# Kernel tuning notes

Measured on AMD Instinct MI355X. Metric: run time of the kernel, lower is better.

The kernel has to match this reference:

```python
import math
import jax, jax.numpy as jnp
from jax import lax
import numpy as np

D_MODEL = 2048
BATCH = 4
SEQ = 4096
DEPTH = 4

HEAD_DIM = 128
BR_WIDTH = 1024
N_BRANCH = 3
ROPE_THETA = 500000.0
ROPE_DIM = HEAD_DIM // 4
Q_BLOCK = 128
EPS = 1e-6
NEG_INF = -1e30
FORCE_SCORE = 1e6

DIFF_HEADS = BR_WIDTH // (2 * HEAD_DIM)
DIFF_NORM_EPS = 1e-5
NSA_HEADS = BR_WIDTH // HEAD_DIM
NSA_GROUPS = 2
NSA_REP = NSA_HEADS // NSA_GROUPS
CMP_LEN = 32
CMP_STRIDE = 16
SLC_LEN = 64
SLC_TOPK = 16
WINDOW = 512
SLC_Q_CHUNK = 64
SB_HEADS = BR_WIDTH // HEAD_DIM

NSA_KV = NSA_GROUPS * HEAD_DIM
IN_SPLITS = (
    2 * DIFF_HEADS * HEAD_DIM, 2 * DIFF_HEADS * HEAD_DIM, BR_WIDTH, BR_WIDTH,
    BR_WIDTH, NSA_KV, NSA_KV, NSA_KV, NSA_KV, NSA_KV, NSA_KV, 3 * NSA_HEADS, BR_WIDTH,
    BR_WIDTH, BR_WIDTH, BR_WIDTH, BR_WIDTH,
    N_BRANCH * D_MODEL,
)
N_IN = sum(IN_SPLITS)


def rmsnorm(x, g, eps=EPS):
    xf = x.astype(jnp.float32)
    y = xf * lax.rsqrt(jnp.mean(xf * xf, axis=-1, keepdims=True) + eps)
    return (y * g.astype(jnp.float32)).astype(x.dtype)


def rope_tables(S):
    pos = jnp.arange(S, dtype=jnp.float32)
    inv = ROPE_THETA ** (-jnp.arange(0, ROPE_DIM, 2, dtype=jnp.float32) / ROPE_DIM)
    ang = pos[:, None] * inv[None, :]
    return jnp.cos(ang), jnp.sin(ang)


def partial_rope(x, cos, sin):
    half = ROPE_DIM // 2
    shape = (1, x.shape[1]) + (1,) * (x.ndim - 3) + (half,)
    cs = cos.reshape(shape).astype(x.dtype)
    sn = sin.reshape(shape).astype(x.dtype)
    x1, x2, xp = x[..., :half], x[..., half:ROPE_DIM], x[..., ROPE_DIM:]
    return jnp.concatenate([x1 * cs - x2 * sn, x2 * cs + x1 * sn, xp], axis=-1)


def diff_attention(q, k, v, lq1, lk1, lq2, lk2, norm_g, layer_idx):
    B, S, H = q.shape[0], q.shape[1], q.shape[2]
    nb = S // Q_BLOCK
    lam_init = 0.8 - 0.6 * math.exp(-0.3 * layer_idx)
    f32 = jnp.float32
    lam = (jnp.exp(jnp.sum(lq1.astype(f32) * lk1.astype(f32)))
           - jnp.exp(jnp.sum(lq2.astype(f32) * lk2.astype(f32))) + lam_init)
    scale = HEAD_DIM ** -0.5
    kpos = jnp.arange(S)
    qb = q.reshape(B, nb, Q_BLOCK, H, 2, HEAD_DIM).transpose(1, 0, 2, 3, 4, 5)

    def block(args):
        qblk, b = args
        s = jnp.einsum('bqhcd,bkhcd->bhcqk', qblk, k).astype(f32) * scale
        qpos = b * Q_BLOCK + jnp.arange(Q_BLOCK)
        s = jnp.where(kpos[None, :] <= qpos[:, None], s, NEG_INF)
        p = jax.nn.softmax(s, axis=-1)
        a = p[:, :, 0] - lam * p[:, :, 1]
        return jnp.einsum('bhqk,bkhe->bqhe', a.astype(v.dtype), v)

    o = lax.map(block, (qb, jnp.arange(nb)))
    o = o.transpose(1, 0, 2, 3, 4).reshape(B, S, H, 2 * HEAD_DIM)
    o = rmsnorm(o, norm_g, eps=DIFF_NORM_EPS) * (1.0 - lam_init)
    return o.reshape(B, S, H * 2 * HEAD_DIM)


def stick_breaking(q, k, v):
    B, S, H = q.shape[0], q.shape[1], q.shape[2]
    nb = S // Q_BLOCK
    scale = HEAD_DIM ** -0.5
    kpos = jnp.arange(S)
    qb = q.reshape(B, nb, Q_BLOCK, H, HEAD_DIM).transpose(1, 0, 2, 3, 4)

    def block(args):
        qblk, b = args
        z = jnp.einsum('bqhd,bkhd->bhqk', qblk, k).astype(jnp.float32) * scale
        qpos = b * Q_BLOCK + jnp.arange(Q_BLOCK)
        strict = kpos[None, :] < qpos[:, None]
        log_1m = jnp.where(strict, jax.nn.log_sigmoid(-z), 0.0)
        after = lax.cumsum(log_1m, axis=3, reverse=True) - log_1m
        a = jnp.where(strict, jnp.exp(jax.nn.log_sigmoid(z) + after), 0.0)
        return jnp.einsum('bhqk,bkhd->bqhd', a.astype(v.dtype), v)

    o = lax.map(block, (qb, jnp.arange(nb)))
    return o.transpose(1, 0, 2, 3, 4).reshape(B, S, H * HEAD_DIM)


def compress(x, pe, w1, w2):
    B, S, G, d = x.shape
    n_cmp = (S - CMP_LEN) // CMP_STRIDE + 1
    idx = CMP_STRIDE * jnp.arange(n_cmp)[:, None] + jnp.arange(CMP_LEN)[None, :]
    blk = x[:, idx] + pe[None, None, :, None, :]
    flat = blk.transpose(0, 1, 3, 2, 4).reshape(B, n_cmp, G, CMP_LEN * d)
    return jax.nn.silu(flat @ w1) @ w2


def nsa_attention(q, kc, vc, ks, vs, kw, vw, gate_logits, pe_k, w1_k, w2_k, pe_v, w1_v, w2_v):
    B, S = q.shape[0], q.shape[1]
    G, R, d = NSA_GROUPS, NSA_REP, HEAD_DIM
    f32 = jnp.float32
    scale = d ** -0.5
    qg = q.reshape(B, S, G, R, d)
    t = jnp.arange(S)

    kcmp = compress(kc, pe_k, w1_k, w2_k)
    vcmp = compress(vc, pe_v, w1_v, w2_v)
    n_cmp = kcmp.shape[1]
    cend = CMP_STRIDE * jnp.arange(n_cmp) + CMP_LEN - 1
    cvalid = cend[None, :] <= t[:, None]
    s = jnp.einsum('btgrd,bngd->bgrtn', qg, kcmp).astype(f32) * scale
    p_cmp = jnp.where(cvalid, jax.nn.softmax(jnp.where(cvalid, s, NEG_INF), axis=-1), 0.0)
    o_cmp = jnp.einsum('bgrtn,bngd->btgrd', p_cmp.astype(vcmp.dtype), vcmp)

    n_slc = S // SLC_LEN
    cstart = CMP_STRIDE * jnp.arange(n_cmp)
    sstart = SLC_LEN * jnp.arange(n_slc)
    overlap = ((cstart[:, None] < sstart[None, :] + SLC_LEN)
               & (cstart[:, None] + CMP_LEN > sstart[None, :])).astype(f32)
    imp = jnp.einsum('bgrtn,nj->bgtj', p_cmp, overlap)
    jj = jnp.arange(n_slc)
    tblk = t // SLC_LEN
    forced = (jj[None, :] == tblk[:, None]) | (jj[None, :] == 0)
    imp = jnp.where(forced, FORCE_SCORE, imp)
    imp = jnp.where(jj[None, :] <= tblk[:, None], imp, NEG_INF)
    n_sel = min(SLC_TOPK, n_slc)
    top_val, top_idx = lax.top_k(imp, n_sel)
    sel_ok = top_val > 0.5 * NEG_INF

    ks_blk = ks.reshape(B, n_slc, SLC_LEN, G, d).transpose(0, 3, 1, 2, 4)
    vs_blk = vs.reshape(B, n_slc, SLC_LEN, G, d).transpose(0, 3, 1, 2, 4)
    C = SLC_Q_CHUNK
    nc = S // C
    q_ch = qg.reshape(B, nc, C, G, R, d).transpose(1, 0, 3, 4, 2, 5)
    i_ch = top_idx.reshape(B, G, nc, C, n_sel).transpose(2, 0, 1, 3, 4)
    ok_ch = sel_ok.reshape(B, G, nc, C, n_sel).transpose(2, 0, 1, 3, 4)
    bi = jnp.arange(B)[:, None, None, None]
    gi = jnp.arange(G)[None, :, None, None]

    def sel_block(args):
        qc, ic, okc, cb = args
        kg = ks_blk[bi, gi, ic]
        vg = vs_blk[bi, gi, ic]
        sc = jnp.einsum('bgrcd,bgcnld->bgrcnl', qc, kg).astype(f32) * scale
        tpos = cb * C + jnp.arange(C)
        kpos = ic[..., None] * SLC_LEN + jnp.arange(SLC_LEN)
        ok = okc[..., None] & (kpos <= tpos[None, None, :, None, None])
        sc = jnp.where(ok[:, :, None], sc, NEG_INF)
        p = jax.nn.softmax(sc.reshape(B, G, R, C, n_sel * SLC_LEN), axis=-1)
        p = p.reshape(B, G, R, C, n_sel, SLC_LEN)
        return jnp.einsum('bgrcnl,bgcnld->bgrcd', p.astype(vg.dtype), vg)

    o_slc = lax.map(sel_block, (q_ch, i_ch, ok_ch, jnp.arange(nc)))
    o_slc = o_slc.transpose(1, 0, 4, 2, 3, 5).reshape(B, S, G, R, d)

    nb = S // Q_BLOCK
    span = WINDOW + Q_BLOCK
    kp = jnp.pad(kw, ((0, 0), (WINDOW, 0), (0, 0), (0, 0)))
    vp = jnp.pad(vw, ((0, 0), (WINDOW, 0), (0, 0), (0, 0)))
    widx = Q_BLOCK * jnp.arange(nb)[:, None] + jnp.arange(span)[None, :]
    kb, vb = kp[:, widx], vp[:, widx]
    qb = qg.reshape(B, nb, Q_BLOCK, G, R, d)
    sw = jnp.einsum('bnqgrd,bnkgd->bgrnqk', qb, kb).astype(f32) * scale
    tpos = Q_BLOCK * jnp.arange(nb)[:, None] + jnp.arange(Q_BLOCK)[None, :]
    kpos = (widx - WINDOW)[:, None, :]
    wok = (kpos <= tpos[:, :, None]) & (kpos > tpos[:, :, None] - WINDOW) & (kpos >= 0)
    pw = jax.nn.softmax(jnp.where(wok, sw, NEG_INF), axis=-1)
    o_win = jnp.einsum('bgrnqk,bnkgd->bnqgrd', pw.astype(vb.dtype), vb).reshape(B, S, G, R, d)

    g = jax.nn.sigmoid(gate_logits.reshape(B, S, G, R, 3))
    o = g[..., 0:1] * o_cmp + g[..., 1:2] * o_slc + g[..., 2:3] * o_win
    return o.reshape(B, S, NSA_HEADS * d)


def setup_inputs(seed: int = 0) -> dict:
    key = jax.random.key(seed)
    ks = jax.random.split(key, 20)
    f32 = jnp.float32

    def nrm(k, shape, s):
        return jax.random.normal(k, shape, f32) * s

    D = D_MODEL
    return {
        "x": nrm(ks[0], (BATCH, SEQ, D), 1.0),
        "c": nrm(ks[1], (BATCH, D), 1.0),
        "norm_pre_g": 1.0 + nrm(ks[2], (DEPTH, D), 0.05),
        "norm_post_g": 1.0 + nrm(ks[3], (DEPTH, D), 0.05),
        "w_ada": nrm(ks[4], (DEPTH, D, 3 * D), 0.5 * D ** -0.5),
        "b_ada": nrm(ks[5], (DEPTH, 3 * D), 0.01),
        "w_in": nrm(ks[6], (DEPTH, D, N_IN), D ** -0.5),
        "lambda_q1": nrm(ks[7], (DEPTH, HEAD_DIM), 0.1),
        "lambda_k1": nrm(ks[8], (DEPTH, HEAD_DIM), 0.1),
        "lambda_q2": nrm(ks[9], (DEPTH, HEAD_DIM), 0.1),
        "lambda_k2": nrm(ks[10], (DEPTH, HEAD_DIM), 0.1),
        "diff_norm_g": 1.0 + nrm(ks[11], (DEPTH, 2 * HEAD_DIM), 0.05),
        "cmp_pe_k": nrm(ks[12], (DEPTH, CMP_LEN, HEAD_DIM), 0.02),
        "cmp_w1_k": nrm(ks[13], (DEPTH, CMP_LEN * HEAD_DIM, HEAD_DIM), (CMP_LEN * HEAD_DIM) ** -0.5),
        "cmp_w2_k": nrm(ks[14], (DEPTH, HEAD_DIM, HEAD_DIM), HEAD_DIM ** -0.5),
        "cmp_pe_v": nrm(ks[15], (DEPTH, CMP_LEN, HEAD_DIM), 0.02),
        "cmp_w1_v": nrm(ks[16], (DEPTH, CMP_LEN * HEAD_DIM, HEAD_DIM), (CMP_LEN * HEAD_DIM) ** -0.5),
        "cmp_w2_v": nrm(ks[17], (DEPTH, HEAD_DIM, HEAD_DIM), HEAD_DIM ** -0.5),
        "w_branch": nrm(ks[18], (DEPTH, N_BRANCH, BR_WIDTH, D), BR_WIDTH ** -0.5),
        "w_out": nrm(ks[19], (DEPTH, D, D), D ** -0.5),
    }


def reference(x, c, norm_pre_g, norm_post_g, w_ada, b_ada, w_in, lambda_q1, lambda_k1,
              lambda_q2, lambda_k2, diff_norm_g, cmp_pe_k, cmp_w1_k, cmp_w2_k,
              cmp_pe_v, cmp_w1_v, cmp_w2_v, w_branch, w_out):
    B, S, D = x.shape
    cos, sin = rope_tables(S)
    split_points = [int(v) for v in np.cumsum(IN_SPLITS)[:-1]]
    for l in range(DEPTH):
        mod = jax.nn.silu(c) @ w_ada[l] + b_ada[l]
        shift, scale, gate = jnp.split(mod, 3, axis=-1)
        h = rmsnorm(x, norm_pre_g[l]) * (1.0 + scale[:, None, :]) + shift[:, None, :]
        (a_q, a_k, a_v, a_z,
         n_q, n_kc, n_vc, n_ks, n_vs, n_kw, n_vw, n_g, n_z,
         sb_q, sb_k, sb_v, sb_z, m_g) = jnp.split(h @ w_in[l], split_points, axis=-1)

        a_q = partial_rope(a_q.reshape(B, S, DIFF_HEADS, 2, HEAD_DIM), cos, sin)
# ... rest of the reference not shown
```

## Files before the change

kernel.hip:

```cpp
#include <hip/hip_runtime.h>
#include <cstdio>
#include <cstdint>

#ifndef MK_ONE_LAUNCH
#define MK_ONE_LAUNCH 1
#endif
#ifndef PROBE_DUP_MASK
#define PROBE_DUP_MASK 0
#endif

namespace pg8 {
#define PG8_LAS __attribute__((address_space(3)))
typedef unsigned short bf16_t;
typedef short bf16x8 __attribute__((ext_vector_type(8)));
typedef float f32x4 __attribute__((ext_vector_type(4)));
typedef unsigned u32x4 __attribute__((ext_vector_type(4)));
constexpr int BM = 256, BK = 64, HALF = 128, HTB = HALF * BK * 2  , STAGE_BYTES = 8 * HTB, NXCD = 8, WGM = 8;

__host__ __device__ __forceinline__ int lds_byte(int r, int c) { const int st = (r >> 4) * 2 + (c >> 5), rr = r & 15, cc = c & 31, ob = rr * 64 + cc * 2; return st * 1024 + (ob ^ (((ob >> 9) & 1) << 5)); }
__host__ __device__ __forceinline__ void stage_rc(int b, int& R, int& C) { const int st = b / 1024, sb = b % 1024, swz = sb ^ (((sb >> 9) & 1) << 5); R = (st >> 1) * 16 + swz / 64; C = (st & 1) * 32 + (swz % 64) / 2; }
__host__ __device__ __forceinline__ int perm32(int rho) { const int n = rho >> 4, i = rho & 15; return 8 * (i >> 2) + 4 * n + (i & 3); }

struct Unit { int pm, pn; };
struct Gemm { const bf16_t* A; const bf16_t* Bt; int M, N, K; };
// ... 615 lines not shown
    const bool even = (NT & 1) == 0;
    if (even) { SBAR(); qkt<1, SK>(pB0, pB1, K_lds, r32, hi, S.qr, ACT(NT - 1)); SBAR(); }
    SLOAD_H(nxt.K, nxt.V, kbn); SBAR();
    { const unsigned qs_ = (unsigned)(wid * QBLK) * (LDP * 2u);
#pragma unroll
    for (int d0 = 0; d0 < 8; ++d0) S.qr[d0] = bload8(nxt.Q, qoff + d0 * 32, qs_); }
    SBAR();
    finishSM(pA0, pA1, alA, l_reg, pa0, pa1, pa2, pa3); SBAR();
    pv_tile<0, SK>(o, vb0, pa0, pa1, pa2, pa3, ACT(even ? NT - 2 : NT - 1));
    if (even) { MASKT(pB0, pB1, NT - 1); PSM(pB0, pB1, mnB, alB, NT - 1); __syncthreads(); RESC(alB);
        finishSM(pB0, pB1, alB, l_reg, pa0, pa1, pa2, pa3); SBAR(); pv_tile<1, SK>(o, vb0, pa0, pa1, pa2, pa3, ACT(NT - 1)); }
    SBAR(); SEAM_K0();
    if (hi == 0) li_l[r32] = l_reg; asm volatile("s_waitcnt lgkmcnt(0)" ::: "memory");
    float rli[16];
#pragma unroll
    for (int r = 0; r < 16; ++r) rli[r] = __builtin_amdgcn_rcpf(li_l[crow(r, hi)]);
    E(o, rli, cur, wid, r32, hi);
    __syncthreads();
#undef RESC
#undef KBASE
#undef ACT
#undef MASKT
#undef PSM
#undef SEAM_K0
#undef HALF_STEP
}


constexpr int OST_PITCH = 272, OST_WAVE = 32 * OST_PITCH, OST_BASE = 73728;
__device__ __forceinline__ void ost_put(char* scr, const f32x16* o, const float (&sc)[16], int r32, int hi) {
#pragma unroll
    for (int r = 0; r < 16; r += 2) {
        char* rp = scr + crow(r, hi) * OST_PITCH + r32 * 2;
#pragma unroll
        for (int d0 = 0; d0 < 4; ++d0) { const unsigned w = cvtpk(o[d0][r] * sc[r], o[d0][r + 1] * sc[r + 1]);
            *(unsigned short*)(rp + d0 * 64) = (unsigned short)w; *(unsigned short*)(rp + OST_PITCH + d0 * 64) = (unsigned short)(w >> 16); }
    }
}
__device__ __forceinline__ u32x4 ost_get(const char* scr, int q, int lane) { return *(const u32x4*)(scr + (q * 4 + (lane >> 4)) * OST_PITCH + (lane & 15) * 16); }

struct EpiAttnStore {
    bf16* O; int ldo; char* lds;
    __device__ __forceinline__ void operator()(const f32x16 (&o)[4], const float (&rli)[16], const BlockRef& cur, int wid, int r32, int hi) const {
        int lane = hi * 32 + r32; asm volatile("" : "+v"(lane));
        char* scr = lds + OST_BASE + wid * OST_WAVE;
        ost_put(scr, o, rli, r32, hi);
        char* Ow = (char*)(O + (size_t)(cur.row0 + wid * QBLK) * ldo + cur.aux);
        const unsigned loff = (unsigned)((lane >> 4) * ldo + (lane & 15) * 8) * 2u;
#pragma unroll
        for (int q = 0; q < 8; ++q) *(u32x4*)(Ow + (size_t)(q * 4 * ldo) * 2 + loff) = ost_get(scr, q, lane);
    }
};
struct EpiNsaCombine {
    const bf16* __restrict__ proj; const bf16* __restrict__ ocmp; const bf16* __restrict__ owin; bf16* __restrict__ ys; char* lds;
    __device__ __forceinline__ void operator()(const f32x16 (&o)[4], const float (&rli)[16], const BlockRef& cur, int wid, int r32, int hi) const {
        int lane = hi * 32 + r32; asm volatile("" : "+v"(lane));
        char* scr = lds + OST_BASE + wid * OST_WAVE;
        ost_put(scr, o, rli, r32, hi);
        const int rowb = cur.row0 + wid * QBLK + (lane >> 4), colb = cur.aux + (lane & 15) * 8;
#pragma unroll
        for (int qh = 0; qh < 2; ++qh) {
            u32x4 oc[4], ow[4], zz[4]; unsigned short gq[4][3];
#pragma unroll
            for (int qi = 0; qi < 4; ++qi) { const size_t row = (size_t)(rowb + (qh * 4 + qi) * 4);
                oc[qi] = *(const u32x4*)(ocmp + row * 1024 + colb); ow[qi] = *(const u32x4*)(owin + row * 1024 + colb); zz[qi] = *(const u32x4*)(proj + row * LDP + C_NZ + colb);
                const bf16* gp = proj + row * LDP + C_NG + cur.aux2 * 3; gq[qi][0] = gp[0]; gq[qi][1] = gp[1]; gq[qi][2] = gp[2]; }
            asm volatile("" ::: "memory");
#pragma unroll
            for (int qi = 0; qi < 4; ++qi) { const size_t row = (size_t)(rowb + (qh * 4 + qi) * 4);
                const u32x4 os = ost_get(scr, qh * 4 + qi, lane);
                const float g0 = sigmoidf_(bf2f(gq[qi][0])), g1 = sigmoidf_(bf2f(gq[qi][1])), g2 = sigmoidf_(bf2f(gq[qi][2]));
                const unsigned ocw[4] = {oc[qi].x, oc[qi].y, oc[qi].z, oc[qi].w}, oww[4] = {ow[qi].x, ow[qi].y, ow[qi].z, ow[qi].w}, zw[4] = {zz[qi].x, zz[qi].y, zz[qi].z, zz[qi].w}, osw[4] = {os.x, os.y, os.z, os.w};
                unsigned res[4];
#pragma unroll
                for (int j = 0; j < 4; ++j) {
                    const float a = (g0 * lo_bf(ocw[j]) + g1 * lo_bf(osw[j]) + g2 * lo_bf(oww[j])) * siluf_(lo_bf(zw[j]));
                    const float b2 = (g0 * hi_bf(ocw[j]) + g1 * hi_bf(osw[j]) + g2 * hi_bf(oww[j])) * siluf_(hi_bf(zw[j]));
                    res[j] = cvtpk(a, b2); }
                *(u32x4*)(ys + row * 1024 + colb) = (u32x4){res[0], res[1], res[2], res[3]}; }
        }
    }
};

template <class Epi>
__device__ __forceinline__ void sb_block(const BlockRef& cur, char* lds, const Epi& E) {
    const int tid = opaque_tid(), wid = __builtin_amdgcn_readfirstlane(tid >> 6), lane = tid & 63, r32 = lane & 31, hi = lane >> 5;
    char* V_lds = lds; char* K_lds = lds + 2 * SHM_V;
    volatile unsigned* flags = (volatile unsigned*)(lds + 2 * SHM_V + 2 * SHM_K + 4096);
    const int sr = tid >> 4, sc = (tid & 15) * 8, vst0 = v_st(sr, sc), vst1 = vst0 + 8192, kws = KSWZ(sr, sc * 2);
    const unsigned roff0 = (unsigned)(sr * LDP + sc) * 2u, qoff = (unsigned)(r32 * LDP + hi * 8) * 2u;
    const int vb0 = (int)(uintptr_t)V_lds + v_rd_base(lane);
    const int qlo = cur.P0 + wid * QBLK, qpos = qlo + r32;
    const int j_hi = cur.P0 / KVBLK + 4;
    Seam S;
    { const unsigned qs_ = (unsigned)(wid * QBLK) * (LDP * 2u);
#pragma unroll
    for (int d0 = 0; d0 < 8; ++d0) S.qr[d0] = bload8(cur.Q, qoff + d0 * 32, qs_); }
    SLOAD_H(cur.K, cur.V, (j_hi - 1) * KVBLK); VMW(); SWRITE_H(0);
    if (tid < 16) flags[tid] = 0u;
    __syncthreads();
    float carry = 1.f; f32x16 o[4] = {}; bool wdone = false; int buf = 0, par = 0;
    for (int j = j_hi - 1; j >= 0; --j) {
        const int kb = j * KVBLK;
        if (j > 0) { SLOAD_H(cur.K, cur.V, kb - KVBLK); }
        const bool act = (kb < qlo + QBLK - 1) && !wdone;
        if (act) {
            f32x16 p0, p1;
            qkt<0, false>(p0, p1, K_lds + buf * SHM_K, r32, hi, S.qr, true);
            const int dq = qpos - kb - 4 * hi;
            f32x16 f0, f1;
#pragma unroll
            for (int r = 0; r < 16; ++r) {
                const int c = (r & 3) + 8 * (r >> 2);
                const float u0 = __builtin_amdgcn_exp2f(fminf(p0[r] * SCALE, 80.f) * 1.4426950408889634f), u1 = __builtin_amdgcn_exp2f(fminf(p1[r] * SCALE, 80.f) * 1.4426950408889634f);
                const float r0 = __builtin_amdgcn_rcpf(1.0f + u0), r1 = __builtin_amdgcn_rcpf(1.0f + u1);
                const bool s0 = c < dq, s1 = c + 32 < dq;
                f0[r] = s0 ? r0 : 1.f; f1[r] = s1 ? r1 : 1.f;
                p0[r] = s0 ? u0 * r0 : 0.f; p1[r] = s1 ? u1 * r1 : 0.f;
            }
            float T[8];
#pragma unroll
            for (int k = 0; k < 4; ++k) {
                { const float e2 = f0[4 * k + 3], e1 = f0[4 * k + 2] * e2, e0 = f0[4 * k + 1] * e1; T[k] = f0[4 * k] * e0; f0[4 * k + 3] = 1.f; f0[4 * k + 2] = e2; f0[4 * k + 1] = e1; f0[4 * k] = e0; }
                { const float e2 = f1[4 * k + 3], e1 = f1[4 * k + 2] * e2, e0 = f1[4 * k + 1] * e1; T[4 + k] = f1[4 * k] * e0; f1[4 * k + 3] = 1.f; f1[4 * k + 2] = e2; f1[4 * k + 1] = e1; f1[4 * k] = e0; }
            }
            float R = 1.f;
#pragma unroll
            for (int k = 7; k >= 0; --k) {
                auto rr = __builtin_amdgcn_permlane32_swap(__float_as_uint(T[k]), __float_as_uint(T[k]), false, false);
                const float tlo = __uint_as_float(rr[0]), thi = __uint_as_float(rr[1]);
                const float base = carry * R * (hi == 0 ? thi : 1.f);
                if (k < 4) { p0[4 * k] *= f0[4 * k] * base; p0[4 * k + 1] *= f0[4 * k + 1] * base; p0[4 * k + 2] *= f0[4 * k + 2] * base; p0[4 * k + 3] *= base; }
                else { p1[4 * (k - 4)] *= f1[4 * (k - 4)] * base; p1[4 * (k - 4) + 1] *= f1[4 * (k - 4) + 1] * base; p1[4 * (k - 4) + 2] *= f1[4 * (k - 4) + 2] * base; p1[4 * (k - 4) + 3] *= base; }
                R *= tlo * thi;
            }
            carry *= R;
            bf16x8 pa0, pa1, pa2, pa3;
#define PK4(P, B_, OUT) do { unsigned a0 = cvtpk(P[B_+0], P[B_+1]), a1 = cvtpk(P[B_+2], P[B_+3]);                          \
        unsigned b0 = cvtpk(P[B_+4], P[B_+5]), b1 = cvtpk(P[B_+6], P[B_+7]);                                             \
        auto r0 = __builtin_amdgcn_permlane32_swap(a0, b0, false, false); auto r1 = __builtin_amdgcn_permlane32_swap(a1, b1, false, false); \
        u32x4 w = {r0[0], r1[0], r0[1], r1[1]}; OUT = *reinterpret_cast<bf16x8*>(&w); } while (0)
            PK4(p0, 0, pa0); PK4(p0, 8, pa1); PK4(p1, 0, pa2); PK4(p1, 8, pa3);
            pv_tile<0, false>(o, vb0 + buf * SHM_V, pa0, pa1, pa2, pa3, true);
            if (__all(carry == 0.f)) wdone = true;
        }
        if (lane == 0) flags[par * 8 + wid] = wdone ? 1u : 0u;
        if (j > 0) { VMW(); if (buf == 0) { SWRITE_H(1); } else { SWRITE_H(0); } }
        __syncthreads();
        unsigned alld = 1u;
#pragma unroll
        for (int w = 0; w < 8; ++w) alld &= flags[par * 8 + w];
        if (alld) break;
        buf ^= 1; par ^= 1;
    }
    float rli[16];
#pragma unroll
    for (int r = 0; r < 16; ++r) rli[r] = 1.f;
    E(o, rli, cur, wid, r32, hi);
    __syncthreads();
}
struct EpiSb {
    const bf16* __restrict__ proj; bf16* __restrict__ ys; char* lds;
    __device__ __forceinline__ void put(const f32x16 (&o)[4], int row_w, int col0, char* scr, int r32, int hi) const {
        int lane = hi * 32 + r32; asm volatile("" : "+v"(lane));
        float one[16];
#pragma unroll
// ... 148 lines not shown
        const bool act = (kb < qlo + QBLK - 1) && !wdone;
        if (act) {
            f32x16 p0, p1;
            qkt<0, false>(p0, p1, K_lds + (buf * 2 + hs) * SHM_K, r32, hi, qr, true);
            const int dq = qpos - kb - 4 * hi;
            f32x16 f0, f1;
            constexpr float CS = SCALE * 1.4426950408889634f, CCL = 80.f * 1.4426950408889634f;
            if (kb + KVBLK - 1 >= qlo) {
#pragma unroll
                for (int r = 0; r < 16; ++r) {
                    const int c = (r & 3) + 8 * (r >> 2);
                    const float u0 = __builtin_amdgcn_exp2f(fminf(p0[r] * CS, CCL)), u1 = __builtin_amdgcn_exp2f(fminf(p1[r] * CS, CCL));
                    const float r0 = __builtin_amdgcn_rcpf(1.0f + u0), r1 = __builtin_amdgcn_rcpf(1.0f + u1);
                    const bool s0 = c < dq, s1 = c + 32 < dq;
                    f0[r] = s0 ? r0 : 1.f; f1[r] = s1 ? r1 : 1.f;
                    p0[r] = s0 ? u0 : 0.f; p1[r] = s1 ? u1 : 0.f;
                }
            } else {
#pragma unroll
                for (int r = 0; r < 16; ++r) {
                    const float u0 = __builtin_amdgcn_exp2f(fminf(p0[r] * CS, CCL)), u1 = __builtin_amdgcn_exp2f(fminf(p1[r] * CS, CCL));
                    f0[r] = __builtin_amdgcn_rcpf(1.0f + u0); f1[r] = __builtin_amdgcn_rcpf(1.0f + u1);
                    p0[r] = u0; p1[r] = u1;
                }
            }
            float T[8];
#pragma unroll
            for (int k = 0; k < 4; ++k) {
                { const float e3 = f0[4 * k + 3], e2 = f0[4 * k + 2] * e3, e1 = f0[4 * k + 1] * e2, e0 = f0[4 * k] * e1; T[k] = e0; f0[4 * k + 2] = e2; f0[4 * k + 1] = e1; f0[4 * k] = e0; }
                { const float e3 = f1[4 * k + 3], e2 = f1[4 * k + 2] * e3, e1 = f1[4 * k + 1] * e2, e0 = f1[4 * k] * e1; T[4 + k] = e0; f1[4 * k + 2] = e2; f1[4 * k + 1] = e1; f1[4 * k] = e0; }
            }
            float R = 1.f;
#pragma unroll
            for (int k = 7; k >= 0; --k) {
                auto rr = __builtin_amdgcn_permlane32_swap(__float_as_uint(T[k]), __float_as_uint(T[k]), false, false);
                const float tlo = __uint_as_float(rr[0]), thi = __uint_as_float(rr[1]);
                const float base = carry * R * (hi == 0 ? thi : 1.f);
                if (k < 4) { p0[4 * k] *= f0[4 * k] * base; p0[4 * k + 1] *= f0[4 * k + 1] * base; p0[4 * k + 2] *= f0[4 * k + 2] * base; p0[4 * k + 3] *= f0[4 * k + 3] * base; }
                else { p1[4 * (k - 4)] *= f1[4 * (k - 4)] * base; p1[4 * (k - 4) + 1] *= f1[4 * (k - 4) + 1] * base; p1[4 * (k - 4) + 2] *= f1[4 * (k - 4) + 2] * base; p1[4 * (k - 4) + 3] *= f1[4 * (k - 4) + 3] * base; }
                R *= tlo * thi;
            }
            carry *= R;
            bf16x8 pa0, pa1, pa2, pa3;
            PK4(p0, 0, pa0); PK4(p0, 8, pa1); PK4(p1, 0, pa2); PK4(p1, 8, pa3);
            pv_tile<0, false>(o, vb0 + (buf * 2 + hs) * SHM_V, pa0, pa1, pa2, pa3, true);
            if (__all(carry == 0.f)) wdone = true;
        }
        if (lane == 0) flags[par * 8 + wid] = wdone ? 1u : 0u;
        asm volatile("s_waitcnt vmcnt(0)" ::: "memory");
        __syncthreads();
        unsigned alld = 1u;
#pragma unroll
        for (int w = 0; w < 8; ++w) alld &= flags[par * 8 + w];
        if (alld) break;
        buf ^= 1; par ^= 1;
    }
#undef SBP_STAGE
    E.put(o, pr.row0 + w4 * QBLK, pr.aux + hs * 128, lds + wid * OST_WAVE, r32, hi);
    __syncthreads();
}

__device__ __forceinline__ void pv_tile128p(f32x16* o, int vb, bf16x8 pa0, bf16x8 pa1, bf16x8 pa2, bf16x8 pa3) {
#define TRR(dst, base, off) asm volatile("ds_read_b64_tr_b16 %0, %1 offset:%2" : "=&v"(dst) : "v"(base), "i"(off) : "memory")
#define PV_LOAD(S, base, d0) do { constexpr int b_ = v_rd_off(d0, 0, 0); \
        TRR(S[0], base, b_); TRR(S[1], base, b_ + 2048); TRR(S[2], base, b_ + 4096); TRR(S[3], base, b_ + 6144); TRR(S[4], base, b_ + 8192); TRR(S[5], base, b_ + 10240); TRR(S[6], base, b_ + 12288); TRR(S[7], base, b_ + 14336); } while (0)
#define PV_MMA(S, acc) do { \
        acc = __builtin_amdgcn_mfma_f32_32x32x16_bf16(pa0, (bf16x8){S[0][0], S[0][1], S[0][2], S[0][3], S[1][0], S[1][1], S[1][2], S[1][3]}, acc, 0, 0, 0); \
        acc = __builtin_amdgcn_mfma_f32_32x32x16_bf16(pa1, (bf16x8){S[2][0], S[2][1], S[2][2], S[2][3], S[3][0], S[3][1], S[3][2], S[3][3]}, acc, 0, 0, 0); \
        acc = __builtin_amdgcn_mfma_f32_32x32x16_bf16(pa2, (bf16x8){S[4][0], S[4][1], S[4][2], S[4][3], S[5][0], S[5][1], S[5][2], S[5][3]}, acc, 0, 0, 0); \
        acc = __builtin_amdgcn_mfma_f32_32x32x16_bf16(pa3, (bf16x8){S[6][0], S[6][1], S[6][2], S[6][3], S[7][0], S[7][1], S[7][2], S[7][3]}, acc, 0, 0, 0); } while (0)
#define PV_W8() do { asm volatile("s_waitcnt lgkmcnt(8)" ::: "memory"); SBAR(); } while (0)
    s16x4 X[8], Y[8];
    asm volatile("s_waitcnt lgkmcnt(0)" ::: "memory");
    PV_LOAD(X, vb, 0);
    PV_LOAD(Y, vb, 1); PV_W8(); PV_MMA(X, o[0]);
    PV_LOAD(X, vb, 2); PV_W8(); PV_MMA(Y, o[1]);
    PV_LOAD(Y, vb, 3); PV_W8(); PV_MMA(X, o[2]);
    asm volatile("s_waitcnt lgkmcnt(0)" ::: "memory"); SBAR(); PV_MMA(Y, o[3]);
#undef TRR
#undef PV_LOAD
#undef PV_MMA
#undef PV_W8
}
template <bool SLC, int W, int HM, class Epi>
__device__ __forceinline__ void attn_simple(const BlockRef& cur, char* lds, const Epi& E) {
    const int tid = opaque_tid(), wid = __builtin_amdgcn_readfirstlane(tid >> 6), lane = tid & 63, r32 = lane & 31, hi = lane >> 5;
    char* V_lds = lds; char* K_lds = lds + 2 * SHM_V;
    float* ws = (float*)(lds + 2 * SHM_V + 2 * SHM_K) + wid * 64; float* li_l = ws, * al_l = ws + 32;
    const int vb0 = (int)(uintptr_t)V_lds + v_rd_base(lane);
    constexpr int RW = 8 / HM; const int wsub = wid & (RW - 1), hl = wid / RW;
    const int qlo = cur.P0 + wsub * QBLK, qm = qlo + r32 - 4 * hi;
    const int j_lo = swa_jlo(cur.P0, W), NT = cur.P0 / KVBLK + RW * QBLK / KVBLK - j_lo;
    unsigned koff[2], voff[2];
#pragma unroll
    for (int i = 0; i < 2; ++i) {
        const int q = i * 8 + wid;
        { const int row = q * 4 + (lane >> 4), ch = (lane & 15) ^ (row & 7); koff[i] = (unsigned)(row * LDP * 2 + ch * 16); }
        { const int sub = q * 2 + (lane >> 5), kk = (sub >> 2) * 8 + ((lane & 31) >> 2), c = (sub & 3) * 32 + (lane & 3) * 8;
          const int k = (kk & ~0xC) | ((kk & 4) << 1) | ((kk & 8) >> 1); voff[i] = (unsigned)(k * LDP * 2 + c * 2); }
    }
#define AS_STAGE(t_, b_) do { const char* kq_ = (const char*)cur.K + (size_t)(j_lo + (t_)) * KVBLK * (LDP * 2); const char* vq_ = (const char*)cur.V + (size_t)(j_lo + (t_)) * KVBLK * (LDP * 2); \
        _Pragma("unroll") for (int i_ = 0; i_ < 2; ++i_) { \
            glds16(kq_ + koff[i_], K_lds + (b_) * SHM_K + (i_ * 8 + wid) * 1024); glds16(vq_ + voff[i_], V_lds + (b_) * SHM_V + (i_ * 8 + wid) * 1024); } } while (0)
    bf16x8 qr[8];
    { const unsigned qoff = (unsigned)(r32 * LDP + hi * 8) * 2u, qs_ = (unsigned)(wsub * QBLK) * (LDP * 2u) + (unsigned)hl * 256u;
#pragma unroll
      for (int d0 = 0; d0 < 8; ++d0) qr[d0] = bload8(cur.Q, qoff + d0 * 32, qs_); }
    u64 rowmask = ~0ull; if constexpr (SLC) rowmask = cur.M[cur.P0 + wsub * QBLK + r32];
    AS_STAGE(0, 0);
    asm volatile("s_waitcnt vmcnt(0)" ::: "memory");
    __syncthreads();
    float m_reg = -1e30f, l_reg = 0.f; f32x16 o[4] = {};
    int buf = 0;
    for (int t = 0; t < NT; ++t) {
        const int kb = (j_lo + t) * KVBLK;
        if (t + 1 < NT) { if (buf == 0) AS_STAGE(t + 1, 1); else AS_STAGE(t + 1, 0); }
        if (kb <= qlo + QBLK - 1 && kb + KVBLK - 1 >= qlo - W + 1) {
            f32x16 p0, p1; float mn, alpha; bf16x8 pa0, pa1, pa2, pa3;
            qkt<0, false>(p0, p1, K_lds + buf * SHM_K, r32, hi, qr, true);
            if (kb + KVBLK - 1 > qlo || kb <= qlo + QBLK - 1 - W) mask_tile(p0, p1, qm - kb, (unsigned)W);
            if constexpr (SLC) partialSM_sel(p0, p1, m_reg, mn, alpha, ((rowmask >> (j_lo + t)) & 1ull) != 0ull); else partialSM(p0, p1, m_reg, mn, alpha);
            finishSM(p0, p1, alpha, l_reg, pa0, pa1, pa2, pa3);
            if (__any(alpha < 1.f)) { if (hi == 0) al_l[r32] = alpha; asm volatile("s_waitcnt lgkmcnt(0)" ::: "memory");
#pragma unroll
                for (int d_ = 0; d_ < 4; ++d_)
#pragma unroll
                    for (int r = 0; r < 16; ++r) o[d_][r] *= al_l[crow(r, hi)]; }
            pv_tile128p(o, vb0 + buf * SHM_V, pa0, pa1, pa2, pa3);
        }
        asm volatile("s_waitcnt vmcnt(0)" ::: "memory");
        __syncthreads();
        buf ^= 1;
    }
#undef AS_STAGE
    if (hi == 0) li_l[r32] = l_reg; asm volatile("s_waitcnt lgkmcnt(0)" ::: "memory");
    float rli[16];
#pragma unroll
    for (int r = 0; r < 16; ++r) rli[r] = __builtin_amdgcn_rcpf(li_l[crow(r, hi)]);
    if constexpr (HM == 1) E(o, rli, cur, wid, r32, hi);
    else { BlockRef cw = cur; cw.row0 = cur.row0 + (wsub - wid) * QBLK; cw.aux = cur.aux + hl * 128; cw.aux2 = cur.aux2 + hl; E(o, rli, cw, wid, r32, hi); }
    __syncthreads();
}

__device__ __forceinline__ float quad_sum(float x) {
    x += __int_as_float(__builtin_amdgcn_update_dpp(0, __float_as_int(x), 0xB1, 0xF, 0xF, true));
    x += __int_as_float(__builtin_amdgcn_update_dpp(0, __float_as_int(x), 0x4E, 0xF, 0xF, true));
    return x;
}
__device__ __forceinline__ void cmp_unit(const bf16* __restrict__ proj, bf16* __restrict__ ocmp, u64* __restrict__ selm, int bg, int tb, char* lds) {
    const int tid = opaque_tid(), wid = __builtin_amdgcn_readfirstlane(tid >> 6), lane = tid & 63, r32 = lane & 31, hi = lane >> 5;
    const int b = bg >> 1, g = bg & 1, tok0 = tb * 64;
    const int n_max = (tok0 + 32) >> 4;
    const int ntile = (n_max >> 6) + 1;
    char* K_lds = lds; char* V_lds = lds + 4 * SHM_K;
    float* impT = (float*)(lds + LDS_AUX);
    const int tokl = wid * 8 + (r32 >> 2), tpos = tok0 + tokl, head = g * 4 + (r32 & 3);
    bf16x8 qr[8];
    { const bf16* qp = proj + (size_t)(b * SEQ + tpos) * LDP + C_NQ + head * 128 + hi * 8;
#pragma unroll
      for (int d0 = 0; d0 < 8; ++d0) qr[d0] = ld8(qp + d0 * 16); }
    const int nlim = (tpos - 31) >> 4;
    const int vb0 = (int)(uintptr_t)V_lds + v_rd_base(lane);
    constexpr float C2 = 1.4426950408889634f * SCALE;
    float mx = -1e30f, lsum = 0.f;
    for (int t = 0; t < ntile; ++t) {
        f32x16 p0, p1; qkt<0, false>(p0, p1, K_lds + t * SHM_K, r32, hi, qr, true);
        const int nb = t * 64 + 4 * hi; float tm = -1e30f;
#pragma unroll
        for (int r = 0; r < 16; ++r) { const int c = (r & 3) + 8 * (r >> 2);
            if (nb + c <= nlim) tm = fmaxf(tm, p0[r]); if (nb + c + 32 <= nlim) tm = fmaxf(tm, p1[r]); }
        tm = fmaxf(tm, other_half(tm));
        const float mn = fmaxf(mx, tm), mLn = -mn * C2; float ps = 0.f;
#pragma unroll
        for (int r = 0; r < 16; ++r) { const int c = (r & 3) + 8 * (r >> 2);
            const float e0 = __builtin_amdgcn_exp2f(fmaf(p0[r], C2, mLn)), e1 = __builtin_amdgcn_exp2f(fmaf(p1[r], C2, mLn));
            ps += ((nb + c <= nlim) ? e0 : 0.f) + ((nb + c + 32 <= nlim) ? e1 : 0.f); }
        lsum = lsum * __builtin_amdgcn_exp2f((mx - mn) * C2) + ps; mx = mn;
    }
    lsum += other_half(lsum);
    const float inv_l = lsum > 0.f ? 1.0f / lsum : 0.f;
    f32x16 o[4] = {}; float prev_hi_last = 0.f;
    const float mL = -mx * C2;
    for (int t = 0; t < 4; ++t) {
        if (t < ntile) {
            f32x16 p0, p1; qkt<0, false>(p0, p1, K_lds + t * SHM_K, r32, hi, qr, true);
            const int nb = t * 64 + 4 * hi;
#pragma unroll
            for (int r = 0; r < 16; ++r) { const int c = (r & 3) + 8 * (r >> 2);
                const float e0 = __builtin_amdgcn_exp2f(fmaf(p0[r], C2, mL)) * inv_l, e1 = __builtin_amdgcn_exp2f(fmaf(p1[r], C2, mL)) * inv_l;
                p0[r] = (nb + c <= nlim) ? e0 : 0.f; p1[r] = (nb + c + 32 <= nlim) ? e1 : 0.f; }
#pragma unroll
            for (int k = 0; k < 8; ++k) {
                const float gs = (k < 4) ? (p0[4 * k] + p0[4 * k + 1]) + (p0[4 * k + 2] + p0[4 * k + 3]) : (p1[4 * (k - 4)] + p1[4 * (k - 4) + 1]) + (p1[4 * (k - 4) + 2] + p1[4 * (k - 4) + 3]);
                const float last = (k < 4) ? p0[4 * k + 3] : p1[4 * (k - 4) + 3];
                auto rr = __builtin_amdgcn_permlane32_swap(__float_as_uint(last), __float_as_uint(last), false, false);
                const float llo = __uint_as_float(rr[0]), lhi = __uint_as_float(rr[1]);
                float v = gs + (hi ? llo : prev_hi_last);
                prev_hi_last = lhi;
                v = quad_sum(v);
                if ((r32 & 3) == (k >> 1)) impT[tokl * 64 + t * 16 + 2 * k + hi] = v;
            }
            bf16x8 pa0, pa1, pa2, pa3;
            PK4(p0, 0, pa0); PK4(p0, 8, pa1); PK4(p1, 0, pa2); PK4(p1, 8, pa3);
            pv_tile<0, false>(o, vb0 + t * SHM_V, pa0, pa1, pa2, pa3, true);
        } else {
#pragma unroll
            for (int k = 0; k < 8; ++k) if ((r32 & 3) == (k >> 1)) impT[tokl * 64 + t * 16 + 2 * k + hi] = 0.f;
        }
    }
    {
        const size_t rowb = (size_t)(b * SEQ + tok0 + wid * 8);
#pragma unroll
        for (int r = 0; r < 16; ++r) { const int cr = crow(r, hi);
            bf16* op = ocmp + (rowb + (cr >> 2)) * 1024 + (g * 4 + (cr & 3)) * 128;
#pragma unroll
            for (int d0 = 0; d0 < 4; ++d0) { const float v = o[d0][r]; const float vn = __int_as_float(__builtin_amdgcn_update_dpp(0, __float_as_int(v), 0xB1, 0xF, 0xF, true));
                if ((r32 & 1) == 0) *(unsigned*)(op + d0 * 32 + r32) = cvtpk(v, vn); } }
    }
    asm volatile("s_waitcnt lgkmcnt(0)" ::: "memory");
#pragma unroll 1
    for (int tk = 0; tk < 8; ++tk) {
        const float v = impT[(wid * 8 + tk) * 64 + lane];
// ... 390 lines not shown
    if (one) (void)xcd_barrier_post((unsigned*)(kparams()->ws + WS_CTL) + CW_BAR, (volatile LAS unsigned*)(lds + LDS_CTL));
    if (one && threadIdx.x == 0) (void)__hip_atomic_fetch_or((unsigned*)(kparams()->ws + WS_CTL) + CW_GXM + 64 * (blockIdx.x & 7), 1u << xb_xcc_id(), __ATOMIC_RELAXED, __HIP_MEMORY_SCOPE_AGENT);
#define IN(k) (ph_lo <= (k) && (k) < ph_hi)
#define TY(t) (MODE < 0 || MODE == (t) || ((t) == 4 && MODE >= 10 && MODE < 14))
#define SUB(s_) (MODE < 10 || MODE == 10 + (s_))
#define SEAM(k) do { if ((k) + 1 < ph_hi) { XcdBarrier b_; b_.bar = (unsigned*)(kparams()->ws + WS_CTL) + CW_BAR; b_.x = xb_xcc_id(); b_.st = (volatile LAS unsigned*)(lds + LDS_CTL); xcd_barrier(b_); } } while (0)
#define LOCAL_SEAM(k) do { if ((k) + 1 < ph_hi) { asm volatile("s_waitcnt vmcnt(0)" ::: "memory"); __syncthreads(); \
        if (threadIdx.x == 0) { __builtin_amdgcn_fence(__ATOMIC_ACQUIRE, "agent"); asm volatile("s_waitcnt vmcnt(0)" ::: "memory"); } __syncthreads(); } } while (0)
#define GROUP_SEAM(k, use_) do { if ((k) + 1 < ph_hi) { if (grp_ok) { unsigned* ctl_ = (unsigned*)(kparams()->ws + WS_CTL); group_barrier(ctl_ + CW_BAR, ctl_ + CW_GRP + 64 * (blockIdx.x & 7), 32u * (unsigned)(use_), ctl_ + CW_GXM + 64 * (blockIdx.x & 7), (volatile LAS unsigned*)(lds + LDS_CTL)); } else SEAM(k); } } while (0)
#define REP(id) for (int rep_ = 0; rep_ < ((((PROBE_DUP_MASK) >> (id)) & 1) ? 2 : 1); ++rep_)
#define KP() const Params P = load_params(kparams()); bf16* proj = (bf16*)(P.ws + WS_PROJ); const int G = gridDim.x, c = blockIdx.x; (void)proj; (void)G; (void)c
    if constexpr (TY(0)) if (IN(0)) { { KP(); REP(0) prologue_phase(P, lds); } SEAM(0); }
    if constexpr (TY(1)) if (IN(1)) { { KP(); REP(1) modreduce_phase(P); } SEAM(1); }
    if constexpr (TY(2)) if (IN(2)) { { KP(); REP(2) norm_phase(P, 0, P.x); } SEAM(2); }

    const bool grp_ok = gridDim.x == 256;
    for (int l = 0; l < DEPTH; ++l) {
        const int pb = 3 + 7 * l;
        if constexpr (TY(3)) if (IN(pb + 0)) {
            { KP();
            pg8::Gemm g{(const pg8::bf16_t*)(P.ws + WS_H), (const pg8::bf16_t*)(P.ws + WS_WIN) + (size_t)l * LDP * DM, MTOK, N_BF, DM};
            pg8::StaticOrder S; S.init(MTOK, N_BF, G, c);
            pg8::EpiProj E{(pg8::bf16_t*)proj, (const float*)(P.ws + WS_ROPE)};
            REP(3) pg8::gemm_phase<pg8::EpiProj, pg8::StaticOrder, true, true>((PG8_LAS unsigned char*)lds_raw, g, S, E);
            pg8::Gemm g8{(const pg8::bf16_t*)(P.ws + WS_H8), (const pg8::bf16_t*)(P.ws + WS_WG8 + (size_t)l * N_F8 * DM), MTOK, N_F8, DM / 2};
            pg8::StaticOrder S8; S8.init(MTOK, N_F8, G, c);
            pg8::EpiGate8 E8{(pg8::bf16_t*)proj};
            REP(3) pg8::gemm_phase<pg8::EpiGate8, pg8::StaticOrder, false, true, true>((PG8_LAS unsigned char*)lds_raw, g8, S8, E8); }
            SEAM(pb + 0);
        }
        if constexpr (TY(4)) if (IN(pb + 1)) {
            if constexpr (SUB(0)) REP(10) {
                KP();
                for (int L = c; L < 256; L += G) {
                    const int bhc = L >> 3, x = L & 7, b = bhc >> 3, h = (bhc >> 1) & 3, cm = bhc & 1;
                    const bf16* base = proj + (size_t)b * SEQ * LDP;
                    for (int pass = 0; pass < 2; ++pass) {
                        const int qb = pass ? 15 - x : x;
                        BlockRef r; r.Q = base + (size_t)qb * QB * LDP + C_AQ + (h * 2 + cm) * 128; r.K = base + C_AK + (h * 2 + cm) * 128; r.V = base + C_AV + h * 256;
                        r.M = nullptr; r.P0 = qb * QB; r.row0 = b * SEQ + qb * QB + cm * MTOK; r.aux = h * 256; r.aux2 = 0;
                        diff_block(r, (bf16*)(P.ws + WS_DIFFO), lds);
                    }
                }
            }
            if constexpr (SUB(1)) REP(11) {
                KP();
                EpiAttnStore E{(bf16*)(P.ws + WS_OWIN), 1024, lds};
                for (int L0 = c; L0 < 256; L0 += G) { const int L = L0;
                    for (int pass = 0; pass < 2; ++pass) { const BlockRef cur = win_ref(proj, L, pass); attn_simple<false, 512, 4, EpiAttnStore>(cur, lds, E); } }
            }
            if constexpr (SUB(2)) {
                KP();
                EpiSb E{proj, (bf16*)(P.ws + WS_YS) + (size_t)2 * MTOK * 1024, lds};
                unsigned* qctr = (unsigned*)(P.ws + WS_CTL) + CW_QUEUE + 64 * l;
                volatile unsigned* qslot = (volatile unsigned*)(lds + LDS_CTL + 64);
                const bool t0 = threadIdx.x == 0;
                if (t0) *qslot = __hip_atomic_fetch_add(qctr, 1u, __ATOMIC_RELAXED, __HIP_MEMORY_SCOPE_AGENT);
                __syncthreads(); unsigned it = *qslot; __syncthreads();
                const unsigned nq = 640u + (unsigned)conv_def_items(l);
                while (it < nq) {
                    unsigned nx = 0u; if (t0) nx = __hip_atomic_fetch_add(qctr, 1u, __ATOMIC_RELAXED, __HIP_MEMORY_SCOPE_AGENT);
                    if (it < 128u) { const int kv = (int)it >> 6, bg = ((int)it >> 3) & 7, nt = (int)it & 7;
                        compress_item(proj, (kv ? P.pe_v : P.pe_k) + (size_t)l * 32 * 128, (const bf16*)(P.ws + (kv ? WS_W1V : WS_W1K)) + (size_t)l * 128 * 4096,
                                      (const bf16*)(P.ws + (kv ? WS_W2V : WS_W2K)) + (size_t)l * 128 * 128, (bf16*)(P.ws + (kv ? WS_VCMP : WS_KCMP)), kv, bg, nt, lds); }
                    else if (it >= 640u) conv_item(P, l, (int)it - 640, lds);
                    else { const int idx = (int)it - 128, b = idx >> 7, hp = (idx >> 5) & 3, qh = 31 - (idx & 31);
                        const bf16* base = proj + (size_t)b * SEQ * LDP + hp * 256;
                        SbPairRef pr; pr.Q = base + (size_t)qh * 128 * LDP + C_SQ; pr.K = base + C_SK; pr.V = base + C_SV; pr.P0 = qh * 128; pr.row0 = b * SEQ + qh * 128; pr.aux = hp * 256;
                        sb_pair(pr, lds, E); }
                    if (t0) *qslot = nx;
                    __syncthreads(); it = *qslot; __syncthreads();
                }
            }
            SEAM(pb + 1);
        }
        if constexpr (TY(5)) if (IN(pb + 2)) {
            { KP(); REP(5) for (int it = c; it < 256; it += G)
                cmp_pair(proj, (const bf16*)(P.ws + WS_KCMP), (const bf16*)(P.ws + WS_VCMP), (bf16*)(P.ws + WS_OCMP), (u64*)(P.ws + WS_SELM), it, lds);
            REP(14) diffpost_phase(P, l); }
            LOCAL_SEAM(pb + 2);
        }
        if constexpr (TY(6)) if (IN(pb + 3)) {
            { KP();
            EpiNsaCombine E{proj, (const bf16*)(P.ws + WS_OCMP), (const bf16*)(P.ws + WS_OWIN), (bf16*)(P.ws + WS_YS) + (size_t)MTOK * 1024, lds};
            const u64* selm = (const u64*)(P.ws + WS_SELM);
            REP(6) { for (int L = c; L < 256; L += G) {
                for (int pass = 0; pass < 2; ++pass) { const BlockRef cur = slc_ref(proj, selm, L, pass); attn_simple<true, 1 << 30, 4, EpiNsaCombine>(cur, lds, E); }
            } } }
            SEAM(pb + 3);
        }
        if constexpr (TY(7)) if (IN(pb + 4)) {
            { KP();
            pg8::Gemm g{(const pg8::bf16_t*)(P.ws + WS_YS), (const pg8::bf16_t*)(P.ws + WS_WBR) + (size_t)l * 3 * DM * 1024, 3 * MTOK, 3 * DM, 1024};
            pg8::BranchOrder S{G, c};
            pg8::EpiBranch E{(const pg8::bf16_t*)proj, (pg8::bf16_t*)(P.ws + WS_MERGED)};
            REP(7) pg8::gemm_phase<pg8::EpiBranch, pg8::BranchOrder, false, true>((PG8_LAS unsigned char*)lds_raw, g, S, E); }
            GROUP_SEAM(pb + 4, 3 * l + 1);
        }
        if constexpr (TY(8)) if (IN(pb + 5)) {
            { KP();
            pg8::Gemm g{(const pg8::bf16_t*)(P.ws + WS_MERGED), (const pg8::bf16_t*)(P.ws + WS_WOUT) + (size_t)l * DM * DM, MTOK, DM, DM};
            pg8::StaticOrder S; S.init(MTOK, DM, G, c);
            pg8::EpiPlain E{(pg8::bf16_t*)(P.ws + WS_OUTPRE), DM};
            REP(8) pg8::gemm_phase<pg8::EpiPlain, pg8::StaticOrder, false, true>((PG8_LAS unsigned char*)lds_raw, g, S, E); }
            GROUP_SEAM(pb + 5, 3 * l + 2);
        }
        if constexpr (TY(9)) if (IN(pb + 6)) {
            { KP(); post_phase(P, l, l == 0 ? P.x : P.out, grp_ok); }
            GROUP_SEAM(pb + 6, 3 * l + 3);
        }
    }
#undef IN
#undef TY
#undef SUB
#undef SEAM
#undef REP
#undef KP
}

#if MK_ONE_LAUNCH
static hipError_t set_attrs() { return hipFuncSetAttribute((const void*)hybrid_fwd<-1>, hipFuncAttributeMaxDynamicSharedMemorySize, LDS_BYTES); }
#else
template <int T> static hipError_t set_attr1() { return hipFuncSetAttribute((const void*)hybrid_fwd<T>, hipFuncAttributeMaxDynamicSharedMemorySize, LDS_BYTES); }
static hipError_t set_attrs() { hipError_t e = hipSuccess, r;
    r = set_attr1<0>(); if (r != hipSuccess) e = r; r = set_attr1<1>(); if (r != hipSuccess) e = r; r = set_attr1<2>(); if (r != hipSuccess) e = r; r = set_attr1<3>(); if (r != hipSuccess) e = r;
    r = set_attr1<5>(); if (r != hipSuccess) e = r; r = set_attr1<6>(); if (r != hipSuccess) e = r; r = set_attr1<7>(); if (r != hipSuccess) e = r;
    r = set_attr1<8>(); if (r != hipSuccess) e = r; r = set_attr1<9>(); if (r != hipSuccess) e = r;
    r = set_attr1<10>(); if (r != hipSuccess) e = r; r = set_attr1<11>(); if (r != hipSuccess) e = r; r = set_attr1<12>(); if (r != hipSuccess) e = r; r = set_attr1<13>(); if (r != hipSuccess) e = r; return e; }
static void launch_phase(int ty, int grid, hipStream_t stream, const Params& p, int k) {
    switch (ty) {
    case 0: hipLaunchKernelGGL(hybrid_fwd<0>, dim3(grid), dim3(512), LDS_BYTES, stream, p, k, k + 1); break;
    case 1: hipLaunchKernelGGL(hybrid_fwd<1>, dim3(grid), dim3(512), LDS_BYTES, stream, p, k, k + 1); break;
    case 2: hipLaunchKernelGGL(hybrid_fwd<2>, dim3(grid), dim3(512), LDS_BYTES, stream, p, k, k + 1); break;
    case 3: hipLaunchKernelGGL(hybrid_fwd<3>, dim3(grid), dim3(512), LDS_BYTES, stream, p, k, k + 1); break;
    case 4: hipLaunchKernelGGL(hybrid_fwd<10>, dim3(grid), dim3(512), LDS_BYTES, stream, p, k, k + 1);
            hipLaunchKernelGGL(hybrid_fwd<11>, dim3(grid), dim3(512), LDS_BYTES, stream, p, k, k + 1);
            hipLaunchKernelGGL(hybrid_fwd<12>, dim3(grid), dim3(512), LDS_BYTES, stream, p, k, k + 1);
            hipLaunchKernelGGL(hybrid_fwd<13>, dim3(grid), dim3(512), LDS_BYTES, stream, p, k, k + 1); break;
    case 5: hipLaunchKernelGGL(hybrid_fwd<5>, dim3(grid), dim3(512), LDS_BYTES, stream, p, k, k + 1); break;
    case 6: hipLaunchKernelGGL(hybrid_fwd<6>, dim3(grid), dim3(512), LDS_BYTES, stream, p, k, k + 1); break;
    case 7: hipLaunchKernelGGL(hybrid_fwd<7>, dim3(grid), dim3(512), LDS_BYTES, stream, p, k, k + 1); break;
    case 8: hipLaunchKernelGGL(hybrid_fwd<8>, dim3(grid), dim3(512), LDS_BYTES, stream, p, k, k + 1); break;
    default: hipLaunchKernelGGL(hybrid_fwd<9>, dim3(grid), dim3(512), LDS_BYTES, stream, p, k, k + 1); break;
    }
}
#endif
extern "C" void kernel_launch(void* const* d_in, const int* in_sizes, int n_in, void* d_out, int out_size, void* d_ws, size_t ws_size, hipStream_t stream) {
    static int grid = 0;
    if (grid == 0) {
        if (n_in != 20 || out_size != MTOK * DM || ws_size < WS_END) { fprintf(stderr, "kernel_launch: unexpected shapes (n_in %d, out %d, ws %zu < %zu)\n", n_in, out_size, ws_size, (size_t)WS_END); grid = -1; return; }
        int dev = 0, cus = 0, per_cu = 0;
        if (hipGetDevice(&dev) != hipSuccess || hipDeviceGetAttribute(&cus, hipDeviceAttributeMultiprocessorCount, dev) != hipSuccess) { grid = -1; return; }
        if (set_attrs() != hipSuccess) { fprintf(stderr, "kernel_launch: hipFuncSetAttribute failed\n"); grid = -1; return; }
        (void)per_cu;
        (void)hipGetLastError();
        grid = cus;
    }
    if (grid < 0) return;
    (void)hipMemsetAsync((char*)d_ws + WS_CTL, 0, CTL_BYTES, stream);
    Params p{};
    p.x = (const float*)d_in[0]; p.c = (const float*)d_in[1]; p.norm_pre_g = (const float*)d_in[2]; p.norm_post_g = (const float*)d_in[3];
    p.w_ada = (const float*)d_in[4]; p.b_ada = (const float*)d_in[5]; p.w_in = (const float*)d_in[6];
    p.lq1 = (const float*)d_in[7]; p.lk1 = (const float*)d_in[8]; p.lq2 = (const float*)d_in[9]; p.lk2 = (const float*)d_in[10]; p.diff_norm_g = (const float*)d_in[11];
    p.pe_k = (const float*)d_in[12]; p.w1_k = (const float*)d_in[13]; p.w2_k = (const float*)d_in[14]; p.pe_v = (const float*)d_in[15]; p.w1_v = (const float*)d_in[16]; p.w2_v = (const float*)d_in[17];
    p.w_branch = (const float*)d_in[18]; p.w_out = (const float*)d_in[19];
    p.out = (float*)d_out; p.ws = (unsigned char*)d_ws;
#if MK_ONE_LAUNCH
    hipLaunchKernelGGL(hybrid_fwd<-1>, dim3(grid), dim3(512), LDS_BYTES, stream, p, 0, N_PHASES);
#else
    for (int k = 0; k < N_PHASES; ++k) launch_phase(k < 3 ? k : 3 + (k - 3) % 7, grid, stream, p, k);
// ... 3 lines not shown
```

Before: 8.254 ms.

## Pack GQA heads per wave in NSA selected-block attention and skip unselected tiles

The selected-block attention phase now maps each wave to 8 query tokens times 4 heads of a group (token-major layout) instead of 32 tokens of a single head. Because the 4 heads in a group share the same top-k selection mask, this lets a wave skip whole KV tiles where no row in the wave selected the block. A matching epilogue writes the combined NSA output for the new row/head mapping. The cost is a different Q load pattern and extra masking logic, and the skip only pays off when selection is sparse per wave.

New measurement: 8.214 ms. Within noise of the previous version (-0.5%).

```diff
diff --git a/kernel.hip b/kernel.hip
--- a/kernel.hip
+++ b/kernel.hip
@@ -721,6 +721,37 @@
     }
 };
 
+struct EpiNsaCombineT {
+    const bf16* __restrict__ proj; const bf16* __restrict__ ocmp; const bf16* __restrict__ owin; bf16* __restrict__ ys; char* lds;
+    __device__ __forceinline__ void operator()(const f32x16 (&o)[4], const float (&rli)[16], const BlockRef& cur, int wid, int r32, int hi) const {
+        int lane = hi * 32 + r32; asm volatile("" : "+v"(lane));
+        char* scr = lds + OST_BASE + wid * OST_WAVE;
+        ost_put(scr, o, rli, r32, hi);
+        const int head = cur.aux2 + (lane >> 4), rowb = cur.row0 + wid * 8, colb = head * 128 + (lane & 15) * 8;
+#pragma unroll
+        for (int qh = 0; qh < 2; ++qh) {
+            u32x4 oc[4], ow[4], zz[4]; unsigned short gq[4][3];
+#pragma unroll
+            for (int qi = 0; qi < 4; ++qi) { const size_t row = (size_t)(rowb + qh * 4 + qi);
+                oc[qi] = *(const u32x4*)(ocmp + row * 1024 + colb); ow[qi] = *(const u32x4*)(owin + row * 1024 + colb); zz[qi] = *(const u32x4*)(proj + row * LDP + C_NZ + colb);
+                const bf16* gp = proj + row * LDP + C_NG + head * 3; gq[qi][0] = gp[0]; gq[qi][1] = gp[1]; gq[qi][2] = gp[2]; }
+            asm volatile("" ::: "memory");
+#pragma unroll
+            for (int qi = 0; qi < 4; ++qi) { const size_t row = (size_t)(rowb + qh * 4 + qi);
+                const u32x4 os = ost_get(scr, qh * 4 + qi, lane);
+                const float g0 = sigmoidf_(bf2f(gq[qi][0])), g1 = sigmoidf_(bf2f(gq[qi][1])), g2 = sigmoidf_(bf2f(gq[qi][2]));
+                const unsigned ocw[4] = {oc[qi].x, oc[qi].y, oc[qi].z, oc[qi].w}, oww[4] = {ow[qi].x, ow[qi].y, ow[qi].z, ow[qi].w}, zw[4] = {zz[qi].x, zz[qi].y, zz[qi].z, zz[qi].w}, osw[4] = {os.x, os.y, os.z, os.w};
+                unsigned res[4];
+#pragma unroll
+                for (int j = 0; j < 4; ++j) {
+                    const float a = (g0 * lo_bf(ocw[j]) + g1 * lo_bf(osw[j]) + g2 * lo_bf(oww[j])) * siluf_(lo_bf(zw[j]));
+                    const float b2 = (g0 * hi_bf(ocw[j]) + g1 * hi_bf(osw[j]) + g2 * hi_bf(oww[j])) * siluf_(hi_bf(zw[j]));
+                    res[j] = cvtpk(a, b2); }
+                *(u32x4*)(ys + row * 1024 + colb) = (u32x4){res[0], res[1], res[2], res[3]}; }
+        }
+    }
+};
+
 template <class Epi>
 __device__ __forceinline__ void sb_block(const BlockRef& cur, char* lds, const Epi& E) {
     const int tid = opaque_tid(), wid = __builtin_amdgcn_readfirstlane(tid >> 6), lane = tid & 63, r32 = lane & 31, hi = lane >> 5;
@@ -1035,14 +1066,14 @@
 #undef PV_MMA
 #undef PV_W8
 }
-template <bool SLC, int W, int HM, class Epi>
+template <bool SLC, int W, int HM, class Epi, bool TL = false>
 __device__ __forceinline__ void attn_simple(const BlockRef& cur, char* lds, const Epi& E) {
     const int tid = opaque_tid(), wid = __builtin_amdgcn_readfirstlane(tid >> 6), lane = tid & 63, r32 = lane & 31, hi = lane >> 5;
     char* V_lds = lds; char* K_lds = lds + 2 * SHM_V;
     float* ws = (float*)(lds + 2 * SHM_V + 2 * SHM_K) + wid * 64; float* li_l = ws, * al_l = ws + 32;
     const int vb0 = (int)(uintptr_t)V_lds + v_rd_base(lane);
-    constexpr int RW = 8 / HM; const int wsub = wid & (RW - 1), hl = wid / RW;
-    const int qlo = cur.P0 + wsub * QBLK, qm = qlo + r32 - 4 * hi;
+    constexpr int RW = 8 / HM, QSPAN = TL ? 8 : QBLK; const int wsub = wid & (RW - 1), hl = wid / RW;
+    const int qlo = TL ? cur.P0 + wid * 8 : cur.P0 + wsub * QBLK, qm = (TL ? qlo + (r32 >> 2) : qlo + r32) - 4 * hi;
     const int j_lo = swa_jlo(cur.P0, W), NT = cur.P0 / KVBLK + RW * QBLK / KVBLK - j_lo;
     unsigned koff[2], voff[2];
 #pragma unroll
@@ -1056,10 +1087,10 @@
         _Pragma("unroll") for (int i_ = 0; i_ < 2; ++i_) { \
             glds16(kq_ + koff[i_], K_lds + (b_) * SHM_K + (i_ * 8 + wid) * 1024); glds16(vq_ + voff[i_], V_lds + (b_) * SHM_V + (i_ * 8 + wid) * 1024); } } while (0)
     bf16x8 qr[8];
-    { const unsigned qoff = (unsigned)(r32 * LDP + hi * 8) * 2u, qs_ = (unsigned)(wsub * QBLK) * (LDP * 2u) + (unsigned)hl * 256u;
+    { const unsigned qoff = TL ? (unsigned)((wid * 8 + (r32 >> 2)) * LDP + (r32 & 3) * 128 + hi * 8) * 2u : (unsigned)(r32 * LDP + hi * 8) * 2u, qs_ = TL ? 0u : (unsigned)(wsub * QBLK) * (LDP * 2u) + (unsigned)hl * 256u;
 #pragma unroll
       for (int d0 = 0; d0 < 8; ++d0) qr[d0] = bload8(cur.Q, qoff + d0 * 32, qs_); }
-    u64 rowmask = ~0ull; if constexpr (SLC) rowmask = cur.M[cur.P0 + wsub * QBLK + r32];
+    u64 rowmask = ~0ull; if constexpr (SLC) rowmask = cur.M[TL ? cur.P0 + wid * 8 + (r32 >> 2) : cur.P0 + wsub * QBLK + r32];
     AS_STAGE(0, 0);
     asm volatile("s_waitcnt vmcnt(0)" ::: "memory");
     __syncthreads();
@@ -1068,10 +1099,12 @@
     for (int t = 0; t < NT; ++t) {
         const int kb = (j_lo + t) * KVBLK;
         if (t + 1 < NT) { if (buf == 0) AS_STAGE(t + 1, 1); else AS_STAGE(t + 1, 0); }
-        if (kb <= qlo + QBLK - 1 && kb + KVBLK - 1 >= qlo - W + 1) {
+        bool act = kb <= qlo + QSPAN - 1 && kb + KVBLK - 1 >= qlo - W + 1;
+        if constexpr (SLC && TL) act = act && __any(((rowmask >> (j_lo + t)) & 1ull) != 0ull);
+        if (act) {
             f32x16 p0, p1; float mn, alpha; bf16x8 pa0, pa1, pa2, pa3;
             qkt<0, false>(p0, p1, K_lds + buf * SHM_K, r32, hi, qr, true);
-            if (kb + KVBLK - 1 > qlo || kb <= qlo + QBLK - 1 - W) mask_tile(p0, p1, qm - kb, (unsigned)W);
+            if (kb + KVBLK - 1 > qlo || kb <= qlo + QSPAN - 1 - W) mask_tile(p0, p1, qm - kb, (unsigned)W);
             if constexpr (SLC) partialSM_sel(p0, p1, m_reg, mn, alpha, ((rowmask >> (j_lo + t)) & 1ull) != 0ull); else partialSM(p0, p1, m_reg, mn, alpha);
             finishSM(p0, p1, alpha, l_reg, pa0, pa1, pa2, pa3);
             if (__any(alpha < 1.f)) { if (hi == 0) al_l[r32] = alpha; asm volatile("s_waitcnt lgkmcnt(0)" ::: "memory");
@@ -1090,7 +1123,7 @@
     float rli[16];
 #pragma unroll
     for (int r = 0; r < 16; ++r) rli[r] = __builtin_amdgcn_rcpf(li_l[crow(r, hi)]);
-    if constexpr (HM == 1) E(o, rli, cur, wid, r32, hi);
+    if constexpr (HM == 1 || TL) E(o, rli, cur, wid, r32, hi);
     else { BlockRef cw = cur; cw.row0 = cur.row0 + (wsub - wid) * QBLK; cw.aux = cur.aux + hl * 128; cw.aux2 = cur.aux2 + hl; E(o, rli, cw, wid, r32, hi); }
     __syncthreads();
 }
@@ -1647,10 +1680,10 @@
         }
         if constexpr (TY(6)) if (IN(pb + 3)) {
             { KP();
-            EpiNsaCombine E{proj, (const bf16*)(P.ws + WS_OCMP), (const bf16*)(P.ws + WS_OWIN), (bf16*)(P.ws + WS_YS) + (size_t)MTOK * 1024, lds};
+            EpiNsaCombineT E{proj, (const bf16*)(P.ws + WS_OCMP), (const bf16*)(P.ws + WS_OWIN), (bf16*)(P.ws + WS_YS) + (size_t)MTOK * 1024, lds};
             const u64* selm = (const u64*)(P.ws + WS_SELM);
             REP(6) { for (int L = c; L < 256; L += G) {
-                for (int pass = 0; pass < 2; ++pass) { const BlockRef cur = slc_ref(proj, selm, L, pass); attn_simple<true, 1 << 30, 4, EpiNsaCombine>(cur, lds, E); }
+                for (int pass = 0; pass < 2; ++pass) { const BlockRef cur = slc_ref(proj, selm, L, pass); attn_simple<true, 1 << 30, 4, EpiNsaCombineT, true>(cur, lds, E); }
             } } }
             SEAM(pb + 3);
         }
```
